# Optimization experiments

Measured on AMD Instinct MI355X. Metric: run time of the kernel, lower is better.

Reference implementation:

```python
"""Hybrid parallel-head-group decoder trunk (Hymba-style integration), DEPTH layers.

Each layer: adaLN(c) -> pre-RMSNorm -> ONE combined input projection whose columns are
partitioned into three head groups (multi-head latent attention, Conformer convolution
module, chunked causal spatial-gating MLP), each with its own SiLU gate path ->
concatenation over head groups -> ONE output projection -> post-RMSNorm -> adaLN-gated
residual add.

Inputs:  x (BATCH, SEQ, D_MODEL) f32, c (BATCH, D_MODEL) f32, positions (BATCH, SEQ) int32,
         per-layer parameters stacked along a leading DEPTH axis.
Output:  (BATCH, SEQ, D_MODEL)
"""
import jax, jax.numpy as jnp
from jax import lax
import numpy as np

D_MODEL = 1024
BATCH = 4
SEQ = 8192
DEPTH = 2

D_MIX = D_MODEL
NORM_EPS = 1e-6
ATT_HEADS = 4
QK_NOPE_DIM = 128
QK_ROPE_DIM = 64
V_HEAD_DIM = 128
ATT_WIDTH = ATT_HEADS * V_HEAD_DIM
Q_LORA_RANK = D_MODEL // 4
KV_LORA_RANK = D_MODEL // 8
ROPE_THETA = 10000.0
Q_BLOCK = 128
CONV_WIDTH = D_MIX // 4
CONV_KERNEL = 31
SGU_WIDTH = D_MIX // 4
SGU_GROUPS = 4
SGU_GROUP_DIM = SGU_WIDTH // SGU_GROUPS
SGU_CHUNK = 128
IN_SPLITS = (Q_LORA_RANK, KV_LORA_RANK, QK_ROPE_DIM, ATT_WIDTH,
             CONV_WIDTH, CONV_WIDTH, CONV_WIDTH,
             SGU_WIDTH, SGU_WIDTH, SGU_WIDTH)
D_IN = Q_LORA_RANK + KV_LORA_RANK + QK_ROPE_DIM + ATT_WIDTH + 3 * CONV_WIDTH + 3 * SGU_WIDTH


def rms_norm(x, g):
    xf = x.astype(jnp.float32)
    y = xf * lax.rsqrt(jnp.mean(xf * xf, axis=-1, keepdims=True) + NORM_EPS)
    return (y * g.astype(jnp.float32)).astype(x.dtype)


def layer_norm(x, g, b):
    xf = x.astype(jnp.float32)
    mu = jnp.mean(xf, axis=-1, keepdims=True)
    var = jnp.mean(jnp.square(xf - mu), axis=-1, keepdims=True)
    y = (xf - mu) * lax.rsqrt(var + NORM_EPS)
    return (y * g.astype(jnp.float32) + b.astype(jnp.float32)).astype(x.dtype)


def apply_rope(x, cos, sin):
    half = x.shape[-1] // 2
    x1, x2 = x[..., :half], x[..., half:]
    return jnp.concatenate([x1 * cos - x2 * sin, x2 * cos + x1 * sin], axis=-1)


def mla_mixer(q_lat, kv_lat, k_rope, positions, q_norm_g, w_uq, kv_norm_g, w_ukv):
    """Causal multi-head latent attention; returns (B, S, ATT_WIDTH)."""
    B, S, _ = q_lat.shape
    q = (rms_norm(q_lat, q_norm_g) @ w_uq).reshape(B, S, ATT_HEADS, QK_NOPE_DIM + QK_ROPE_DIM)
    q_nope, q_rope = q[..., :QK_NOPE_DIM], q[..., QK_NOPE_DIM:]
    kv = (rms_norm(kv_lat, kv_norm_g) @ w_ukv).reshape(B, S, ATT_HEADS, QK_NOPE_DIM + V_HEAD_DIM)
    k_nope, v = kv[..., :QK_NOPE_DIM], kv[..., QK_NOPE_DIM:]
    inv_freq = ROPE_THETA ** (-jnp.arange(0, QK_ROPE_DIM, 2, dtype=jnp.float32) / QK_ROPE_DIM)
    ang = positions.astype(jnp.float32)[..., None] * inv_freq
    cos, sin = jnp.cos(ang).astype(q.dtype), jnp.sin(ang).astype(q.dtype)
    q_rope = apply_rope(q_rope, cos[:, :, None, :], sin[:, :, None, :])
    k_rope = apply_rope(k_rope, cos, sin)
    scale = (QK_NOPE_DIM + QK_ROPE_DIM) ** -0.5
    nb = S // Q_BLOCK
    qn_blocks = q_nope.reshape(B, nb, Q_BLOCK, ATT_HEADS, QK_NOPE_DIM).transpose(1, 0, 2, 3, 4)
    qr_blocks = q_rope.reshape(B, nb, Q_BLOCK, ATT_HEADS, QK_ROPE_DIM).transpose(1, 0, 2, 3, 4)
    k_pos = jnp.arange(S)

    def one_block(args):
        qn, qr, blk = args
        s = (jnp.einsum('bqhd,bkhd->bhqk', qn, k_nope)
             + jnp.einsum('bqhr,bkr->bhqk', qr, k_rope)).astype(jnp.float32) * scale
        q_pos = blk * Q_BLOCK + jnp.arange(Q_BLOCK)
        s = jnp.where(k_pos[None, :] <= q_pos[:, None], s, -jnp.inf)
        p = jax.nn.softmax(s, axis=-1).astype(v.dtype)
        return jnp.einsum('bhqk,bkhd->bqhd', p, v)

    out = lax.map(one_block, (qn_blocks, qr_blocks, jnp.arange(nb)))
    return out.transpose(1, 0, 2, 3, 4).reshape(B, S, ATT_WIDTH)


def conv_mixer(a, b, conv_w, conv_b, ln_g, ln_b, w_pw2):
    """Conformer conv module: GLU -> causal depthwise conv(31) -> LayerNorm -> swish -> pointwise."""
    h = a * jax.nn.sigmoid(b)
    h = lax.conv_general_dilated(
        h, conv_w[:, None, :].astype(h.dtype), window_strides=(1,),
        padding=[(CONV_KERNEL - 1, 0)],
        dimension_numbers=('NWC', 'WIO', 'NWC'),
        feature_group_count=CONV_WIDTH) + conv_b
    h = jax.nn.silu(layer_norm(h, ln_g, ln_b))
    return h @ w_pw2


def sgu_mixer(u, v, ln_g, ln_b, w_s, b_s):
    """gMLP spatial gating in causal chunks of SGU_CHUNK positions: u * (W_s v + b)."""
    u = jax.nn.gelu(u, approximate=False)
    v = layer_norm(jax.nn.gelu(v, approximate=False), ln_g, ln_b)
    B, S, _ = v.shape
    nc = S // SGU_CHUNK
    v = v.reshape(B, nc, SGU_CHUNK, SGU_GROUPS, SGU_GROUP_DIM)
    causal = jnp.tril(jnp.ones((SGU_CHUNK, SGU_CHUNK), dtype=bool))
    w = jnp.where(causal[None], w_s, jnp.zeros_like(w_s))
    sv = jnp.einsum('gts,bnsgc->bntgc', w, v) + b_s.T[None, None, :, :, None]
    return u * sv.reshape(B, S, SGU_WIDTH)


def hybrid_layer(x, c, positions, w_ada, b_ada, g_pre, g_post, w_in, q_norm_g, w_uq,
                 kv_norm_g, w_ukv, conv_w, conv_b, conv_ln_g, conv_ln_b, w_pw2,
                 sgu_ln_g, sgu_ln_b, w_s, b_s, w_out):
    mod = jax.nn.silu(c) @ w_ada + b_ada
    shift, scale, gate = jnp.split(mod, 3, axis=-1)
    h = rms_norm(x, g_pre) * (1 + scale[:, None, :]) + shift[:, None, :]
    z = h @ w_in
    (q_lat, kv_lat, k_rope, g_att, conv_a, conv_b_in, g_conv,
     sgu_u, sgu_v, g_sgu) = jnp.split(z, np.cumsum(IN_SPLITS)[:-1].tolist(), axis=-1)
    y_att = mla_mixer(q_lat, kv_lat, k_rope, positions, q_norm_g, w_uq, kv_norm_g, w_ukv)
    y_conv = conv_mixer(conv_a, conv_b_in, conv_w, conv_b, conv_ln_g, conv_ln_b, w_pw2)
    y_sgu = sgu_mixer(sgu_u, sgu_v, sgu_ln_g, sgu_ln_b, w_s, b_s)
    y = jnp.concatenate([y_att * jax.nn.silu(g_att),
                         y_conv * jax.nn.silu(g_conv),
                         y_sgu * jax.nn.silu(g_sgu)], axis=-1) @ w_out
    return x + gate[:, None, :] * rms_norm(y, g_post)


def setup_inputs(seed: int = 0) -> dict:
    key = jax.random.key(seed)
    ks = jax.random.split(key, 32)
    f32 = jnp.float32
    L = DEPTH

    def nrm(k, shape, s):
        return jax.random.normal(k, shape, f32) * s

    def gain(k, shape):
        return 1.0 + 0.02 * jax.random.normal(k, shape, f32)

    b_ada = jnp.concatenate([nrm(ks[3], (L, D_MODEL), 0.02),
                             nrm(ks[4], (L, D_MODEL), 0.02),
                             gain(ks[5], (L, D_MODEL))], axis=-1)
    return {
        "x": jax.random.normal(ks[0], (BATCH, SEQ, D_MODEL), f32),
        "c": jax.random.normal(ks[1], (BATCH, D_MODEL), f32),
        "positions": jnp.tile(jnp.arange(SEQ, dtype=jnp.int32)[None, :], (BATCH, 1)),
        "w_ada": nrm(ks[2], (L, D_MODEL, 3 * D_MODEL), 0.1 * D_MODEL ** -0.5),
        "b_ada": b_ada,
        "g_pre": gain(ks[6], (L, D_MODEL)),
        "g_post": gain(ks[7], (L, D_MODEL)),
        "w_in": nrm(ks[8], (L, D_MODEL, D_IN), D_MODEL ** -0.5),
        "q_norm_g": gain(ks[9], (L, Q_LORA_RANK)),
        "w_uq": nrm(ks[10], (L, Q_LORA_RANK, ATT_HEADS * (QK_NOPE_DIM + QK_ROPE_DIM)), Q_LORA_RANK ** -0.5),
        "kv_norm_g": gain(ks[11], (L, KV_LORA_RANK)),
        "w_ukv": nrm(ks[12], (L, KV_LORA_RANK, ATT_HEADS * (QK_NOPE_DIM + V_HEAD_DIM)), KV_LORA_RANK ** -0.5),
        "conv_w": nrm(ks[13], (L, CONV_KERNEL, CONV_WIDTH), CONV_KERNEL ** -0.5),
        "conv_b": nrm(ks[14], (L, CONV_WIDTH), 0.02),
        "conv_ln_g": gain(ks[15], (L, CONV_WIDTH)),
        "conv_ln_b": nrm(ks[16], (L, CONV_WIDTH), 0.02),
        "w_pw2": nrm(ks[17], (L, CONV_WIDTH, CONV_WIDTH), CONV_WIDTH ** -0.5),
        "sgu_ln_g": gain(ks[18], (L, SGU_WIDTH)),
        "sgu_ln_b": nrm(ks[19], (L, SGU_WIDTH), 0.02),
        "w_s": nrm(ks[20], (L, SGU_GROUPS, SGU_CHUNK, SGU_CHUNK), SGU_CHUNK ** -0.5),
        "b_s": gain(ks[21], (L, SGU_GROUPS, SGU_CHUNK)),
        "w_out": nrm(ks[22], (L, D_MIX, D_MODEL), D_MIX ** -0.5),
    }


def reference(x, c, positions, w_ada, b_ada, g_pre, g_post, w_in, q_norm_g, w_uq,
              kv_norm_g, w_ukv, conv_w, conv_b, conv_ln_g, conv_ln_b, w_pw2,
              sgu_ln_g, sgu_ln_b, w_s, b_s, w_out):
    for l in range(DEPTH):
        x = hybrid_layer(x, c, positions, w_ada[l], b_ada[l], g_pre[l], g_post[l], w_in[l],
                         q_norm_g[l], w_uq[l], kv_norm_g[l], w_ukv[l], conv_w[l], conv_b[l],
                         conv_ln_g[l], conv_ln_b[l], w_pw2[l], sgu_ln_g[l], sgu_ln_b[l],
                         w_s[l], b_s[l], w_out[l])
    return x
```

## Files before the change

### kernel.hip

```cpp
#include <hip/hip_runtime.h>
#include <hip/hip_cooperative_groups.h>
#include <cstdio>
#include <cstdint>
namespace cg = cooperative_groups;

#ifndef MK_N_LAUNCHES
#define MK_N_LAUNCHES 1
#endif

#define LAS __attribute__((address_space(3)))
#ifndef PROBE_MASK
#define PROBE_MASK 0
#endif
#ifndef PHMASK
#define PHMASK 0xff
#endif
#define PHEN(k) (((PHMASK) >> (k)) & 1)
typedef unsigned short bf16_t;
typedef short bf16x8 __attribute__((ext_vector_type(8)));
typedef short s16x4 __attribute__((ext_vector_type(4)));
typedef float f32x2 __attribute__((ext_vector_type(2)));
typedef float f32x4 __attribute__((ext_vector_type(4)));
typedef float f32x16 __attribute__((ext_vector_type(16)));
typedef unsigned u32x2 __attribute__((ext_vector_type(2)));
// ... 158 lines not shown
        cur = nxt; cA = nA; cB = nB; ++ui;
        if (wr == 1) PG8_BAR;
    }
    PG8_WAIT_V(0);
    PG8_BAR;
#undef PG8_SA
#undef PG8_SB
#undef PG8_STAGE
#undef PG8_LDA
#undef PG8_LDB
#undef PG8_MMA
#undef PG8_WAIT_V
#undef PG8_WAIT_L
#undef PG8_BAR
#undef PG8_SCHED
}
}

__host__ __device__ __forceinline__ int v_st(int k, int c) { const int kk = (k & ~0xC) | ((k & 4) << 1) | ((k & 8) >> 1); return ((kk >> 3) * 4 + (c >> 5)) * 512 + ((kk & 7) * 32 + (c & 31)) * 2; }
__device__ __forceinline__ int v_rd_base(int lane) { return ((lane & 3) << 3) | (((lane >> 2) & 3) << 6) | (((lane >> 4) & 1) << 5) | (((lane >> 5) & 1) << 8); }
constexpr int v_rd_off(int d0, int ks, int half) { return d0 * 512 + ks * 4096 + half * 2048; }
__device__ __forceinline__ int crow(int r, int hi) { return (r & 3) + 8 * (r >> 2) + 4 * hi; }

enum { EM_Z = 0, EM_F32 = 1, EM_Q = 2, EM_KV = 3, EM_PW2 = 4 };
struct EpiAll {
    static constexpr bool PERM = true;
    int mode; int ldc; void* p0; const void* p1; const void* p2;
    __device__ __forceinline__ void operator()(const f32x4 (&acc)[2][2][4][2], const pg8::Unit& u, int wr, int wc, int fr, int fq) const {
        const int row0 = u.pm * 256 + wr * 64 + fr, col0 = u.pn * 256 + wc * 32 + 8 * fq;
        if (mode == EM_Z) {
            bf16_t* O = (bf16_t*)p0;
#pragma unroll
            for (int ai = 0; ai < 2; ++ai)
#pragma unroll
                for (int m = 0; m < 4; ++m) { bf16_t* rowp = O + (size_t)(row0 + ai * 128 + m * 16) * ldc + col0;
#pragma unroll
                    for (int bj = 0; bj < 2; ++bj) { const f32x4 v0 = acc[ai][bj][m][0], v1 = acc[ai][bj][m][1];
                        u32x4 w; w.x = cvtpk(v0[0], v0[1]); w.y = cvtpk(v0[2], v0[3]); w.z = cvtpk(v1[0], v1[1]); w.w = cvtpk(v1[2], v1[3]);
                        *(u32x4*)(rowp + bj * 128) = w; } }
        } else if (mode == EM_F32) {
            float* C = (float*)p0;
#pragma unroll
            for (int ai = 0; ai < 2; ++ai)
#pragma unroll
                for (int m = 0; m < 4; ++m) { float* rowp = C + (size_t)(row0 + ai * 128 + m * 16) * ldc + col0;
#pragma unroll
                    for (int bj = 0; bj < 2; ++bj)
#pragma unroll
                        for (int n = 0; n < 2; ++n) *(f32x4*)(rowp + bj * 128 + n * 4) = acc[ai][bj][m][n]; }
        } else if (mode == EM_Q) {
            bf16_t* Q = (bf16_t*)p0; const float* cs = (const float*)p1; const float* sn = (const float*)p2;
#pragma unroll
            for (int ai = 0; ai < 2; ++ai)
#pragma unroll
                for (int m = 0; m < 4; ++m) { const int tok = row0 + ai * 128 + m * 16, b = tok >> 13, s = tok & 8191;
#pragma unroll
                    for (int bj = 0; bj < 2; ++bj) { f32x4 v0 = acc[ai][bj][m][0], v1 = acc[ai][bj][m][1]; const int n = col0 + bj * 128;
                        bf16_t* dst;
                        if (u.pn < 2) { const int h = n >> 7, d = n & 127; dst = Q + ((size_t)((b * NH + h) * SEQ + s)) * DQK + d; }
                        else { const int n2 = n - 512, h = n2 >> 6, w = n2 & 63, i0 = w >> 1;
                            const f32x4 c4 = *(const f32x4*)(cs + (size_t)tok * 32 + i0), s4 = *(const f32x4*)(sn + (size_t)tok * 32 + i0);
                            f32x4 a0, a1;
// ... 8 lines not shown
        } else if (mode == EM_KV) {
            unsigned char* KN = (unsigned char*)p0; unsigned char* VI = (unsigned char*)p1;
#pragma unroll
            for (int ai = 0; ai < 2; ++ai)
#pragma unroll
                for (int m = 0; m < 4; ++m) { const int tok = row0 + ai * 128 + m * 16, b = tok >> 13, s = tok & 8191;
#pragma unroll
                    for (int bj = 0; bj < 2; ++bj) { const f32x4 v0 = acc[ai][bj][m][0], v1 = acc[ai][bj][m][1]; const int n = (col0 + bj * 128) & 511;
                        const int h = n >> 7, d = n & 127;
                        const size_t tbase = ((size_t)((b * NH + h) * (SEQ / 64) + (s >> 6))) * 16384;
                        unsigned char* dst = (u.pn < 2) ? KN + tbase + (d >> 3) * 1024 + (s & 63) * 16 : VI + tbase + v_st(s & 63, d);
                        u32x4 wv; wv.x = cvtpk(v0[0], v0[1]); wv.y = cvtpk(v0[2], v0[3]); wv.z = cvtpk(v1[0], v1[1]); wv.w = cvtpk(v1[2], v1[3]);
                        *(u32x4*)dst = wv; } }
        } else {
            bf16_t* YCAT = (bf16_t*)p0; const bf16_t* Z = (const bf16_t*)p1;
#pragma unroll
            for (int ai = 0; ai < 2; ++ai)
#pragma unroll
                for (int m = 0; m < 4; ++m) { const int tok = row0 + ai * 128 + m * 16;
#pragma unroll
                    for (int bj = 0; bj < 2; ++bj) { const f32x4 v0 = acc[ai][bj][m][0], v1 = acc[ai][bj][m][1]; const int c = col0 + bj * 128;
                        const u32x4 g = *(const u32x4*)(Z + (size_t)tok * DINP + ZC_GC + c);
                        u32x4 wv;
                        wv.x = cvtpk(v0[0] * siluf_(lo_bf(g.x)), v0[1] * siluf_(hi_bf(g.x))); wv.y = cvtpk(v0[2] * siluf_(lo_bf(g.y)), v0[3] * siluf_(hi_bf(g.y)));
                        wv.z = cvtpk(v1[0] * siluf_(lo_bf(g.z)), v1[1] * siluf_(hi_bf(g.z))); wv.w = cvtpk(v1[2] * siluf_(lo_bf(g.w)), v1[3] * siluf_(hi_bf(g.w)));
                        *(u32x4*)(YCAT + (size_t)tok * DM + 512 + c) = wv; } }
        }
    }
};

namespace att {
constexpr int SLOT = 40960, NSLOT = 3, VOFF = 24576, LDS_WS = NSLOT * SLOT;
constexpr float THR = 8.f;
#define SBAR() __builtin_amdgcn_sched_barrier(0)
__device__ __forceinline__ void glds16(const void* gsrc, unsigned lds_dst) { unsigned keep;
    asm volatile("s_mov_b32 %0, m0\n\ts_mov_b32 m0, %2\n\ts_nop 0\n\tglobal_load_lds_dwordx4 %1, off\n\ts_mov_b32 m0, %0" : "=&s"(keep) : "v"(gsrc), "s"(lds_dst) : "memory"); }

__device__ __forceinline__ void pv_tile(f32x16* o, int vb, bf16x8 pa0, bf16x8 pa1, bf16x8 pa2, bf16x8 pa3) {
#define TRRD(dst, off) asm volatile("ds_read_b64_tr_b16 %0, %1 offset:%2" : "=&v"(dst) : "v"(vb), "i"(off) : "memory")
#define PV_D0(d0) do { s16x4 l0, l1, l2, l3, h0, h1, h2, h3; constexpr int b_ = v_rd_off(d0, 0, 0); \
        TRRD(l0, b_); TRRD(h0, b_ + 2048); TRRD(l1, b_ + 4096); TRRD(h1, b_ + 6144); TRRD(l2, b_ + 8192); TRRD(h2, b_ + 10240); TRRD(l3, b_ + 12288); TRRD(h3, b_ + 14336); \
        asm volatile("s_waitcnt lgkmcnt(0)" ::: "memory"); SBAR(); \
        o[d0] = __builtin_amdgcn_mfma_f32_32x32x16_bf16(pa0, (bf16x8){l0[0], l0[1], l0[2], l0[3], h0[0], h0[1], h0[2], h0[3]}, o[d0], 0, 0, 0); \
        o[d0] = __builtin_amdgcn_mfma_f32_32x32x16_bf16(pa1, (bf16x8){l1[0], l1[1], l1[2], l1[3], h1[0], h1[1], h1[2], h1[3]}, o[d0], 0, 0, 0); \
        o[d0] = __builtin_amdgcn_mfma_f32_32x32x16_bf16(pa2, (bf16x8){l2[0], l2[1], l2[2], l2[3], h2[0], h2[1], h2[2], h2[3]}, o[d0], 0, 0, 0); \
        o[d0] = __builtin_amdgcn_mfma_f32_32x32x16_bf16(pa3, (bf16x8){l3[0], l3[1], l3[2], l3[3], h3[0], h3[1], h3[2], h3[3]}, o[d0], 0, 0, 0); } while (0)
    PV_D0(0); PV_D0(1); PV_D0(2); PV_D0(3);
#undef PV_D0
// ... 82 lines not shown
        for (int r = 0; r < 16; ++r) ps += p1[r];
        { auto rr = __builtin_amdgcn_permlane32_swap(__float_as_uint(ps), __float_as_uint(ps), false, false);
          ps = __uint_as_float(rr[0]) + __uint_as_float(rr[1]); }
        l_run = l_run * alpha + ps;
        bf16x8 pa0, pa1, pa2, pa3;
#define PK4(P, B_, OUT) do { unsigned a0 = cvtpk(P[B_ + 0], P[B_ + 1]), a1 = cvtpk(P[B_ + 2], P[B_ + 3]); \
        unsigned b0 = cvtpk(P[B_ + 4], P[B_ + 5]), b1 = cvtpk(P[B_ + 6], P[B_ + 7]); \
        auto r0 = __builtin_amdgcn_permlane32_swap(a0, b0, false, false); auto r1 = __builtin_amdgcn_permlane32_swap(a1, b1, false, false); \
        u32x4 w = {r0[0], r1[0], r0[1], r1[1]}; OUT = *reinterpret_cast<bf16x8*>(&w); } while (0)
        PK4(p0, 0, pa0); PK4(p0, 8, pa1); PK4(p1, 0, pa2); PK4(p1, 8, pa3);
#undef PK4
        SBAR();
        pv_tile(o, vb0 + sl_cur, pa0, pa1, pa2, pa3);
        { const int tmp = sl_cur; sl_cur = sl_n1; sl_n1 = sl_n2; sl_n2 = tmp; }
    }
    if (hi == 0) wsf[32 + r32] = l_run;
    asm volatile("s_waitcnt lgkmcnt(0)" ::: "memory");
    const size_t mrow0 = (size_t)b * SEQ + q0 + wid * 32;
#pragma unroll
    for (int r = 0; r < 16; ++r) { const int orow = crow(r, hi); const float rl = 1.f / wsf[32 + orow]; const size_t m = mrow0 + orow;
#pragma unroll
        for (int d0 = 0; d0 < 4; ++d0) { const int col = h * DV + d0 * 32 + r32;
            const float g = bf2f(Z[m * DINP + ZC_GATT + col]);
            const float v = o[d0][r] * rl * siluf_(g);
            const float vn = xor1_f(v);
            if ((r32 & 1) == 0) *(unsigned*)(YCAT + m * DM + col) = cvtpk(v, vn); } }
    asm volatile("s_waitcnt vmcnt(0) lgkmcnt(0)\n\ts_barrier" ::: "memory");
#undef DMA_TILE
}

__device__ __forceinline__ void attn_unit3(int b, int h, int qb, const bf16_t* Q, const unsigned char* KN, const unsigned char* KR, const unsigned char* VI,
                                           const bf16_t* Z, bf16_t* YCAT, char* shm, const int tid) {
    const int lane = tid & 63, r32 = lane & 31, hi = lane >> 5; const int wid = __builtin_amdgcn_readfirstlane(tid >> 6);
    const int q0 = qb * 256, NT = 4 * (qb + 1);
    const int bh = b * NH + h;
    const unsigned lds0 = (unsigned)(uintptr_t)shm;
    LAS float* wsf = (LAS float*)((LAS char*)shm + LDS_WS) + wid * 64;
    LAS float* wsh = wsf + 4 * hi;
    const unsigned char* knsrc = KN + (size_t)bh * (SEQ / 64) * 16384 + wid * 1024 + lane * 16;
    const unsigned char* krsrc = KR + (size_t)b * (SEQ / 64) * 8192 + wid * 1024 + lane * 16;
    const unsigned char* vsrc = VI + (size_t)bh * (SEQ / 64) * 16384 + wid * 1024 + lane * 16;
#define DMA_TILE(t, slot) do { const unsigned d_ = (unsigned)__builtin_amdgcn_readfirstlane(lds0 + (slot) + wid * 1024); \
        glds16(knsrc + (size_t)(t) * 16384, d_); glds16(knsrc + (size_t)(t) * 16384 + 8192, d_ + 8192); glds16(krsrc + (size_t)(t) * 8192, d_ + 16384); \
        glds16(vsrc + (size_t)(t) * 16384, d_ + VOFF); glds16(vsrc + (size_t)(t) * 16384 + 8192, d_ + VOFF + 8192); } while (0)
    const bf16_t* Qw = Q + ((size_t)(bh * SEQ + q0 + wid * 32 + r32)) * DQK;
    bf16x8 qr[12];
#pragma unroll
// ... 104 lines not shown
#pragma unroll
      for (int j = 0; j < 16; j += 2) RMC2(sA, j);
      ROWMAX_FIN(mx0, mx0, pmaxN); DECIDE(pmaxN); }
    for (int T = 0; T < NT; ++T) {
        HSTEP(sA, sB, T, 0, T, 1, true, false);
        const bool more = T + 1 < NT;
        if (more) {
            asm volatile("s_waitcnt vmcnt(0) lgkmcnt(0)\n\ts_barrier" ::: "memory");
        }
        HSTEP(sB, sA, T, 1, T + 1, 0, more, (T + 2 < NT));
        { const int tmp_ = sl_cur; sl_cur = sl_n1; sl_n1 = sl_n2; sl_n2 = tmp_; }
    }
    if (hi == 0) wsf[32 + r32] = l_run;
    asm volatile("s_waitcnt lgkmcnt(0)" ::: "memory");
    { int r32e = r32, hie = hi; asm volatile("" : "+v"(r32e), "+v"(hie));
      const LAS float* wse = wsf + 32 + 4 * hie;
      const size_t mrow0 = (size_t)b * SEQ + q0 + wid * 32 + 4 * hie;
      const bf16_t* zp = Z + mrow0 * DINP + ZC_GATT + h * DV + r32e; bf16_t* yp = YCAT + mrow0 * DM + h * DV + r32e;
#pragma unroll
      for (int r = 0; r < 16; ++r) { const int cr = (r & 3) + 8 * (r >> 2); const float rl = __builtin_amdgcn_rcpf(wse[cr]);
#pragma unroll
          for (int d0 = 0; d0 < 4; ++d0) {
              const float g = bf2f(zp[(size_t)cr * DINP + d0 * 32]);
              const float v = o[d0][r] * rl * siluf_(g);
              const float vn = xor1_f(v);
              if ((r32e & 1) == 0) *(unsigned*)(yp + (size_t)cr * DM + d0 * 32) = cvtpk(v, vn); } } }
    asm volatile("s_waitcnt vmcnt(0) lgkmcnt(0)\n\ts_barrier" ::: "memory");
#undef DMA_TILE
#undef DMAP
#undef MF
#undef KLD1
#undef MASKH
#undef ROWMAX_FIN
#undef DECIDE
#undef PK4
#undef SMC2
#undef SMFIN
#undef TRRD
#undef TRRD4
#undef VF
#undef LGK
#undef RMC2
#undef RMC4
#undef HSTEP
}
#undef SBAR
}
// ... 50 lines not shown
            __builtin_amdgcn_fence(__ATOMIC_ACQUIRE, "agent");
            xb_add(&bar[XB_XGEN(b.x)], 1u);
            asm volatile("s_waitcnt vmcnt(0)" ::: "memory");
        } else {
            XB_SPIN(xb_ld(&bar[XB_XGEN(b.x)]) == gen, bar);
            __builtin_amdgcn_fence(__ATOMIC_ACQUIRE, "agent");
            asm volatile("s_waitcnt vmcnt(0)" ::: "memory");
        }
    }
    __syncthreads();
}

__device__ __forceinline__ float ada_val(const float* adap, const float* bada_l, int l, int b, int e) {
    float s = 0.f;
#pragma unroll
    for (int kc = 0; kc < 16; ++kc) s += adap[((size_t)(kc * 2 + l) * 4 + b) * 3072 + e];
    return s + bada_l[e];
}
struct Args { const void* in[22]; float* out; unsigned char* ws; int ph_lo, ph_hi; };
enum { I_X = 0, I_C, I_POS, I_WADA, I_BADA, I_GPRE, I_GPOST, I_WIN, I_QNG, I_WUQ, I_KVNG, I_WUKV, I_CONVW, I_CONVB, I_CLNG, I_CLNB, I_WPW2, I_SLNG, I_SLNB, I_WS, I_BS, I_WOUT };
constexpr int N_PHASES = 2 + 6 * NLAYER;

__device__ __forceinline__ int wmap(int mat, int n) {
    if (mat == 0) return n < 448 ? n : (n < 512 ? -1 : n - 64);
    if (mat == 2) { if (n < 512) return (n >> 7) * DQK + (n & 127); const int n2 = n - 512, h = n2 >> 6, w = n2 & 63; return h * DQK + DNOPE + 32 * (w & 1) + (w >> 1); }
    if (mat == 3) { const int h = (n & 511) >> 7, d = n & 127; return h * 256 + (n >= 512 ? 128 : 0) + d; }
    return n;
}
__device__ __forceinline__ void transpose_item(const float* W, int Nsrc, bf16_t* WT, int Kd, int mat, LAS float* scr, int kb, int nb, int lane) {
    const int k0 = 64 * kb, n0 = 32 * nb; const int src = wmap(mat, n0 + (lane & 31));
#pragma unroll 8
    for (int i = 0; i < 32; ++i) { const int kk = 2 * i + (lane >> 5); scr[kk * 33 + (lane & 31)] = src >= 0 ? W[(size_t)(k0 + kk) * Nsrc + src] : 0.f; }
    asm volatile("s_waitcnt lgkmcnt(0)" ::: "memory");
    const int c = lane & 7;
#pragma unroll
    for (int j = 0; j < 4; ++j) { const int n = (lane >> 3) + 8 * j; const LAS float* s = scr + (8 * c) * 33 + n;
        u32x4 o; o.x = cvtpk(s[0 * 33], s[1 * 33]); o.y = cvtpk(s[2 * 33], s[3 * 33]); o.z = cvtpk(s[4 * 33], s[5 * 33]); o.w = cvtpk(s[6 * 33], s[7 * 33]);
        *(u32x4*)(WT + (size_t)(n0 + n) * Kd + k0 + 8 * c) = o; }
    asm volatile("s_waitcnt lgkmcnt(0)" ::: "memory");
}

__global__ void __launch_bounds__(NTHREADS, 2) hymba_fwd(Args args) {
    extern __shared__ __attribute__((aligned(16))) unsigned char lds[];
    typedef const __attribute__((address_space(4))) Args* KArgP;
    cg::grid_group grid = cg::this_grid();
    const int ph_lo = args.ph_lo, ph_hi = args.ph_hi;
    const int wave_s = __builtin_amdgcn_readfirstlane(threadIdx.x >> 6);
// ... 78 lines not shown
                f32x4 pa[4], pb[4];
#pragma unroll
                for (int j = 0; j < 4; ++j) { const int c = 4 * lane + 256 * j;
                    pb[j] = *(const f32x4*)(mod + (size_t)b * 3072 + c);
                    pa[j] = *(const f32x4*)(gp + c) * (*(const f32x4*)(mod + (size_t)b * 3072 + DM + c) + 1.f); }
#pragma unroll
                for (int k = 0; k < 4; ++k) { float ss = 0.f;
#pragma unroll
                    for (int j = 0; j < 4; ++j) ss += (v[k][j].x * v[k][j].x + v[k][j].y * v[k][j].y) + (v[k][j].z * v[k][j].z + v[k][j].w * v[k][j].w);
                    const float rstd = rsqrtf(wave_sum(ss) * (1.f / DM) + EPS);
                    u32x2* o8 = (u32x2*)(Hb + (size_t)(m0 + k) * DM) + lane;
#pragma unroll
                    for (int j = 0; j < 4; ++j) { const f32x4 hv = (v[k][j] * rstd) * pa[j] + pb[j];
                        u32x2 w; w.x = cvtpk(hv.x, hv.y); w.y = cvtpk(hv.z, hv.w); o8[64 * j] = w; } }
            }
        } else {
            const int l = (ph - 2) / 6, sub = (ph - 2) % 6;
            const int ngemm = (sub == 0 || sub == 4) ? 1 : (sub == 2 ? 3 : 0);
#pragma nounroll
            for (int gi_ = 0; gi_ < ngemm * (1 + ((PROBE_MASK >> 8) & 1)) && PHEN(2); ++gi_) {
                const int gi = gi_ % ngemm;
                TID_HERE(); PHASE_ROOTS();
                pg8::Gemm g; EpiAll E; int Nn, cc = bx;
                if (sub == 0) { g = pg8::Gemm{Hb, (const bf16_t*)(ws + WS_WIN) + (size_t)l * DINP * DM, MTOK, DINP, DM, DM, DM}; Nn = DINP; E = EpiAll{EM_Z, DINP, Zb, nullptr, nullptr}; }
                else if (sub == 4) { g = pg8::Gemm{YCAT, (const bf16_t*)(ws + WS_WOUT) + (size_t)l * DM * DM, MTOK, DM, DM, DM, DM}; Nn = DM; E = EpiAll{EM_Z, DM, Y16, nullptr, nullptr}; }
                else if (gi == 0) { g = pg8::Gemm{QLN, (const bf16_t*)(ws + WS_WUQ) + (size_t)l * 768 * 256, MTOK, 768, 256, 256, 256}; Nn = 768; E = EpiAll{EM_Q, 0, Qb, cs_t, sn_t}; }
                else if (gi == 1) { g = pg8::Gemm{CONVH, (const bf16_t*)(ws + WS_WPW2) + (size_t)l * CW * CW, MTOK, CW, CW, CW, CW}; Nn = CW; cc = (bx + G / 2) % G; E = EpiAll{EM_PW2, 0, YCAT, Zb, nullptr}; }
                else { g = pg8::Gemm{KVLN, (const bf16_t*)(ws + WS_WUKV) + (size_t)l * 1024 * 256, MTOK, 1024, 256, 256, 256}; Nn = 1024; E = EpiAll{EM_KV, 0, KNb, VIb, nullptr}; }
                pg8::StaticOrder S; S.init(MTOK, Nn, G, cc);
                pg8::gemm_phase<EpiAll>((LAS unsigned char*)lds, g, S, E, tid);
            }
            if (sub == 0) {
            } else if (sub == 1 && PHEN(3)) {
                TID_HERE(); PHASE_ROOTS();
                const float* qng = (const float*)ARG(I_QNG) + l * QLR; const float* kvng = (const float*)ARG(I_KVNG) + l * KVLR;
                const float* cw = (const float*)ARG(I_CONVW) + (size_t)l * CK * CW; const float* cb = (const float*)ARG(I_CONVB) + l * CW;
                const float* clg = (const float*)ARG(I_CLNG) + l * CW; const float* clb = (const float*)ARG(I_CLNB) + l * CW;
                const float* slg = (const float*)ARG(I_SLNG) + l * SW; const float* slb = (const float*)ARG(I_SLNB) + l * SW;
                LAS float* glu = (LAS float*)lds;
                LAS float* cvo = (LAS float*)(lds + 63488);
                LAS bf16_t* sgv = (LAS bf16_t*)(lds + 63488 + 32768);
                for (int tt = vcu; tt < MTOK / 32; tt += G) {
                    const int b = tt >> 8, s0 = (tt & 255) * 32; const size_t m0 = (size_t)b * SEQ + s0;
#pragma unroll
                    for (int pass = 0; pass < 4; ++pass) { const int r = pass * 16 + (tid >> 5), c8 = (tid & 31) * 8;
                        if (r < 62) { const int s = s0 - 30 + r; f32x4 g0 = {0.f, 0.f, 0.f, 0.f}, g1 = {0.f, 0.f, 0.f, 0.f};
                            if (s >= 0) { const bf16_t* zr = Zb + ((size_t)b * SEQ + s) * DINP;
                                const u32x4 a = *(const u32x4*)(zr + ZC_CA + c8), g = *(const u32x4*)(zr + ZC_CB + c8);
                                g0[0] = lo_bf(a.x) * sigmoidf_(lo_bf(g.x)); g0[1] = hi_bf(a.x) * sigmoidf_(hi_bf(g.x)); g0[2] = lo_bf(a.y) * sigmoidf_(lo_bf(g.y)); g0[3] = hi_bf(a.y) * sigmoidf_(hi_bf(g.y));
                                g1[0] = lo_bf(a.z) * sigmoidf_(lo_bf(g.z)); g1[1] = hi_bf(a.z) * sigmoidf_(hi_bf(g.z)); g1[2] = lo_bf(a.w) * sigmoidf_(lo_bf(g.w)); g1[3] = hi_bf(a.w) * sigmoidf_(hi_bf(g.w)); }
                            *(LAS f32x4*)(glu + r * 256 + c8) = g0; *(LAS f32x4*)(glu + r * 256 + c8 + 4) = g1; } }
                    for (int i = 0; i < 4; ++i) { const int tl = 4 * wave + i; const size_t m = m0 + tl; const int s = s0 + tl; const bf16_t* zr = Zb + m * DINP;
                        {
                            const u32x2 z = *(const u32x2*)(zr + ZC_Q + 4 * lane); const float x0 = lo_bf(z.x), x1 = hi_bf(z.x), x2 = lo_bf(z.y), x3 = hi_bf(z.y);
                            const float rstd = rsqrtf(wave_sum((x0 * x0 + x1 * x1) + (x2 * x2 + x3 * x3)) * (1.f / QLR) + EPS);
                            const f32x4 g = *(const f32x4*)(qng + 4 * lane);
                            u32x2 w; w.x = cvtpk(x0 * rstd * g.x, x1 * rstd * g.y); w.y = cvtpk(x2 * rstd * g.z, x3 * rstd * g.w);
                            *(u32x2*)(QLN + m * 256 + 4 * lane) = w; }
                        {
                            float x0 = 0.f, x1 = 0.f, x2 = 0.f, x3 = 0.f;
                            if (lane < 32) { const u32x2 z = *(const u32x2*)(zr + ZC_KV + 4 * lane); x0 = lo_bf(z.x); x1 = hi_bf(z.x); x2 = lo_bf(z.y); x3 = hi_bf(z.y); }
                            const float rstd = rsqrtf(wave_sum((x0 * x0 + x1 * x1) + (x2 * x2 + x3 * x3)) * (1.f / KVLR) + EPS);
                            const f32x4 g = *(const f32x4*)(kvng + 4 * (lane & 31));
                            u32x2 w; w.x = cvtpk(x0 * rstd * g.x, x1 * rstd * g.y); w.y = cvtpk(x2 * rstd * g.z, x3 * rstd * g.w);
                            *(u32x2*)(KVLN + m * 256 + 4 * lane) = w; }
                        if (lane < 32) {
                            const float x1 = bf2f(zr[ZC_KR + lane]), x2 = bf2f(zr[ZC_KR + 32 + lane]);
                            const float c = cs_t[m * 32 + lane], sn = sn_t[m * 32 + lane];
                            const size_t off = ((size_t)(b * (SEQ / 64) + (s >> 6))) * 8192 + (lane >> 2) * 1024 + (s & 63) * 16 + (lane & 3) * 4;
                            *(unsigned*)(KRb + off) = cvtpk(x1 * c - x2 * sn, x2 * c + x1 * sn); }
                        {
                            const u32x2 z = *(const u32x2*)(zr + ZC_SV + 4 * lane);
                            const float x0 = geluf_(lo_bf(z.x)), x1 = geluf_(hi_bf(z.x)), x2 = geluf_(lo_bf(z.y)), x3 = geluf_(hi_bf(z.y));
                            const float mean = wave_sum((x0 + x1) + (x2 + x3)) * (1.f / SW);
                            const float d0 = x0 - mean, d1 = x1 - mean, d2 = x2 - mean, d3 = x3 - mean;
                            const float rstd = rsqrtf(wave_sum((d0 * d0 + d1 * d1) + (d2 * d2 + d3 * d3)) * (1.f / SW) + EPS);
                            const f32x4 g = *(const f32x4*)(slg + 4 * lane), bb = *(const f32x4*)(slb + 4 * lane);
                            u32x2 w; w.x = cvtpk(d0 * rstd * g.x + bb.x, d1 * rstd * g.y + bb.y); w.y = cvtpk(d2 * rstd * g.z + bb.z, d3 * rstd * g.w + bb.w);
                            *(LAS u32x2*)(sgv + tl * 256 + 4 * lane) = w; }
                    }
                    __syncthreads();
                    { const int c = tid & 255, half = tid >> 8; float w[CK];
#pragma unroll
                      for (int j = 0; j < CK; ++j) w[j] = cw[j * CW + c];
                      const float bias = cb[c];
                      for (int g4 = 0; g4 < 4; ++g4) { const int tb = 16 * half + 4 * g4; float v[34];
#pragma unroll
                          for (int k = 0; k < 34; ++k) v[k] = glu[(tb + k) * 256 + c];
#pragma unroll
                          for (int i = 0; i < 4; ++i) { float a = bias;
#pragma unroll
                              for (int j = 0; j < CK; ++j) a += w[j] * v[i + j];
                              cvo[(tb + i) * 256 + c] = a; } } }
                    __syncthreads();
                    for (int i = 0; i < 4; ++i) { const int tl = 4 * wave + i; const size_t m = m0 + tl;
                        const f32x4 xv = *(const LAS f32x4*)(cvo + tl * 256 + 4 * lane);
                        const float mean = wave_sum((xv.x + xv.y) + (xv.z + xv.w)) * (1.f / CW);
                        const float d0 = xv.x - mean, d1 = xv.y - mean, d2 = xv.z - mean, d3 = xv.w - mean;
                        const float rstd = rsqrtf(wave_sum((d0 * d0 + d1 * d1) + (d2 * d2 + d3 * d3)) * (1.f / CW) + EPS);
                        const f32x4 g = *(const f32x4*)(clg + 4 * lane), bb = *(const f32x4*)(clb + 4 * lane);
                        u32x2 w; w.x = cvtpk(siluf_(d0 * rstd * g.x + bb.x), siluf_(d1 * rstd * g.y + bb.y)); w.y = cvtpk(siluf_(d2 * rstd * g.z + bb.z), siluf_(d3 * rstd * g.w + bb.w));
                        *(u32x2*)(CONVH + m * 256 + 4 * lane) = w; }
                    { const int c = tid & 255, half = tid >> 8; unsigned pk[8];
#pragma unroll
                      for (int k = 0; k < 8; ++k) { const unsigned lo = sgv[(16 * half + 2 * k) * 256 + c], hi2 = sgv[(16 * half + 2 * k + 1) * 256 + c]; pk[k] = lo | (hi2 << 16); }
                      bf16_t* dst = SGVT + ((size_t)(m0 >> 7) * 256 + c) * 128 + (s0 & 127) + 16 * half;
                      *(u32x4*)dst = (u32x4){pk[0], pk[1], pk[2], pk[3]}; *(u32x4*)(dst + 8) = (u32x4){pk[4], pk[5], pk[6], pk[7]}; }
                    __syncthreads();
                }
            } else if (sub == 2 && PHEN(4)) {
                TID_HERE(); PHASE_ROOTS();
                { const bf16_t* WsM = (const bf16_t*)(ws + WS_WSM) + (size_t)l * SG * SCH * SCH; const float* bs = (const float*)ARG(I_BS) + l * SG * SCH;
                  const int r32 = lane & 31, hi = lane >> 5, gq = wave >> 1, th = wave & 1;
                  constexpr int UP = 528;
                  LAS unsigned char* ub = (LAS unsigned char*)lds;
                  for (int ck_ = vcu; ck_ < (MTOK / SCH) * (1 + ((PROBE_MASK >> 9) & 1)); ck_ += G) { const int ck = ck_ % (MTOK / SCH);
                      const size_t mc = (size_t)ck * SCH;
                      const bf16_t* Wb = WsM + ((size_t)gq * SCH + 64 * th + r32) * SCH + 8 * hi;
                      const bf16_t* Vb = SGVT + ((size_t)ck * 256 + gq * 64 + r32) * SCH + 8 * hi;
                      bf16x8 wf[2][4], vf[2][4];
#pragma unroll
                      for (int ks = 0; ks < 4; ++ks) { wf[0][ks] = *(const bf16x8*)(Wb + 16 * ks); wf[1][ks] = *(const bf16x8*)(Wb + 32 * SCH + 16 * ks);
                                                       vf[0][ks] = *(const bf16x8*)(Vb + 16 * ks); vf[1][ks] = *(const bf16x8*)(Vb + 32 * SCH + 16 * ks); }
#pragma unroll
                      for (int p = 0; p < 8; ++p) { const int idx = p * NTHREADS + tid, t = idx >> 5, c8 = (idx & 31) * 8;
                          const u32x4 uu = *(const u32x4*)(Zb + (mc + t) * DINP + ZC_SU + c8), gg = *(const u32x4*)(Zb + (mc + t) * DINP + ZC_GS + c8);
                          u32x4 o;
                          o.x = cvtpk(geluf_(lo_bf(uu.x)) * siluf_(lo_bf(gg.x)), geluf_(hi_bf(uu.x)) * siluf_(hi_bf(gg.x)));
                          o.y = cvtpk(geluf_(lo_bf(uu.y)) * siluf_(lo_bf(gg.y)), geluf_(hi_bf(uu.y)) * siluf_(hi_bf(gg.y)));
                          o.z = cvtpk(geluf_(lo_bf(uu.z)) * siluf_(lo_bf(gg.z)), geluf_(hi_bf(uu.z)) * siluf_(hi_bf(gg.z)));
                          o.w = cvtpk(geluf_(lo_bf(uu.w)) * siluf_(lo_bf(gg.w)), geluf_(hi_bf(uu.w)) * siluf_(hi_bf(gg.w)));
                          *(LAS u32x4*)(ub + t * UP + c8 * 2) = o; }
                      f32x16 acc[2][2];
#pragma unroll
                      for (int a = 0; a < 2; ++a)
#pragma unroll
                          for (int bq = 0; bq < 2; ++bq) acc[a][bq] = f32x16{};
#pragma unroll
                      for (int kh = 0; kh < 2; ++kh) {
#pragma unroll
                          for (int ks = 0; ks < 4; ++ks) {
                              acc[0][0] = __builtin_amdgcn_mfma_f32_32x32x16_bf16(vf[0][ks], wf[0][ks], acc[0][0], 0, 0, 0);
                              acc[0][1] = __builtin_amdgcn_mfma_f32_32x32x16_bf16(vf[0][ks], wf[1][ks], acc[0][1], 0, 0, 0);
                              acc[1][0] = __builtin_amdgcn_mfma_f32_32x32x16_bf16(vf[1][ks], wf[0][ks], acc[1][0], 0, 0, 0);
                              acc[1][1] = __builtin_amdgcn_mfma_f32_32x32x16_bf16(vf[1][ks], wf[1][ks], acc[1][1], 0, 0, 0);
                          }
                          if (kh == 0) {
#pragma unroll
                              for (int ks = 0; ks < 4; ++ks) { wf[0][ks] = *(const bf16x8*)(Wb + 64 + 16 * ks); wf[1][ks] = *(const bf16x8*)(Wb + 32 * SCH + 64 + 16 * ks);
                                                               vf[0][ks] = *(const bf16x8*)(Vb + 64 + 16 * ks); vf[1][ks] = *(const bf16x8*)(Vb + 32 * SCH + 64 + 16 * ks); }
                          }
                      }
                      __syncthreads();
#pragma unroll
// ... 102 lines not shown
```

Before: 1.840 ms.

## Fuse gate activations into input-projection epilogue and prefetch conv-phase loads

The input-projection GEMM gets a new epilogue mode. It applies the SiLU gates and the GLU sigmoid and GELU*SiLU pairings directly on the accumulators, and the weight columns are remapped so that paired columns land in the same tile. Downstream consumers (attention output, pw2 epilogue, SGU staging) then read activated values instead of recomputing the transcendentals. Separately, the conv/norm phase now software-prefetches the next tile's Z rows into registers and hoists the per-channel conv weights and norm gains out of the loop. The cost is more register pressure and a tighter coupling of column layout between phases.

```diff
diff --git a/kernel.hip b/kernel.hip
--- a/kernel.hip
+++ b/kernel.hip
@@ -204,7 +204,7 @@
 constexpr int v_rd_off(int d0, int ks, int half) { return d0 * 512 + ks * 4096 + half * 2048; }
 __device__ __forceinline__ int crow(int r, int hi) { return (r & 3) + 8 * (r >> 2) + 4 * hi; }
 
-enum { EM_Z = 0, EM_F32 = 1, EM_Q = 2, EM_KV = 3, EM_PW2 = 4 };
+enum { EM_Z = 0, EM_F32 = 1, EM_Q = 2, EM_KV = 3, EM_PW2 = 4, EM_Z1 = 5 };
 struct EpiAll {
     static constexpr bool PERM = true;
     int mode; int ldc; void* p0; const void* p1; const void* p2;
@@ -220,6 +220,31 @@
                     for (int bj = 0; bj < 2; ++bj) { const f32x4 v0 = acc[ai][bj][m][0], v1 = acc[ai][bj][m][1];
                         u32x4 w; w.x = cvtpk(v0[0], v0[1]); w.y = cvtpk(v0[2], v0[3]); w.z = cvtpk(v1[0], v1[1]); w.w = cvtpk(v1[2], v1[3]);
                         *(u32x4*)(rowp + bj * 128) = w; } }
+        } else if (mode == EM_Z1) {
+            bf16_t* O = (bf16_t*)p0; const int pn = u.pn;
+            const bool paired = (pn == 4) | (pn == 5) | (pn == 7) | (pn == 9), gate = (pn == 2) | (pn == 3) | (pn == 6);
+            const int pcol = (pn == 4 ? 1024 : pn == 5 ? 1152 : pn == 7 ? 1792 : 1920) + wc * 32 + 8 * fq;
+#pragma unroll
+            for (int ai = 0; ai < 2; ++ai)
+#pragma unroll
+                for (int m = 0; m < 4; ++m) { bf16_t* rowb = O + (size_t)(row0 + ai * 128 + m * 16) * ldc;
+                    if (paired) { const f32x4 a0 = acc[ai][0][m][0], a1 = acc[ai][0][m][1], b0 = acc[ai][1][m][0], b1 = acc[ai][1][m][1]; f32x4 r0, r1;
+                        if (pn < 6) {
+#pragma unroll
+                            for (int e = 0; e < 4; ++e) { r0[e] = a0[e] * sigmoidf_(b0[e]); r1[e] = a1[e] * sigmoidf_(b1[e]); } }
+                        else {
+#pragma unroll
+                            for (int e = 0; e < 4; ++e) { r0[e] = geluf_(a0[e]) * siluf_(b0[e]); r1[e] = geluf_(a1[e]) * siluf_(b1[e]); } }
+                        u32x4 w; w.x = cvtpk(r0[0], r0[1]); w.y = cvtpk(r0[2], r0[3]); w.z = cvtpk(r1[0], r1[1]); w.w = cvtpk(r1[2], r1[3]);
+                        *(u32x4*)(rowb + pcol) = w; }
+                    else {
+#pragma unroll
+                        for (int bj = 0; bj < 2; ++bj) { f32x4 v0 = acc[ai][bj][m][0], v1 = acc[ai][bj][m][1];
+                            if (gate) {
+#pragma unroll
+                                for (int e = 0; e < 4; ++e) { v0[e] = siluf_(v0[e]); v1[e] = siluf_(v1[e]); } }
+                            u32x4 w; w.x = cvtpk(v0[0], v0[1]); w.y = cvtpk(v0[2], v0[3]); w.z = cvtpk(v1[0], v1[1]); w.w = cvtpk(v1[2], v1[3]);
+                            *(u32x4*)(rowb + col0 + bj * 128) = w; } } }
         } else if (mode == EM_F32) {
             float* C = (float*)p0;
 #pragma unroll
@@ -274,8 +299,8 @@
                     for (int bj = 0; bj < 2; ++bj) { const f32x4 v0 = acc[ai][bj][m][0], v1 = acc[ai][bj][m][1]; const int c = col0 + bj * 128;
                         const u32x4 g = *(const u32x4*)(Z + (size_t)tok * DINP + ZC_GC + c);
                         u32x4 wv;
-                        wv.x = cvtpk(v0[0] * siluf_(lo_bf(g.x)), v0[1] * siluf_(hi_bf(g.x))); wv.y = cvtpk(v0[2] * siluf_(lo_bf(g.y)), v0[3] * siluf_(hi_bf(g.y)));
-                        wv.z = cvtpk(v1[0] * siluf_(lo_bf(g.z)), v1[1] * siluf_(hi_bf(g.z))); wv.w = cvtpk(v1[2] * siluf_(lo_bf(g.w)), v1[3] * siluf_(hi_bf(g.w)));
+                        wv.x = cvtpk(v0[0] * lo_bf(g.x), v0[1] * hi_bf(g.x)); wv.y = cvtpk(v0[2] * lo_bf(g.y), v0[3] * hi_bf(g.y));
+                        wv.z = cvtpk(v1[0] * lo_bf(g.z), v1[1] * hi_bf(g.z)); wv.w = cvtpk(v1[2] * lo_bf(g.w), v1[3] * hi_bf(g.w));
                         *(u32x4*)(YCAT + (size_t)tok * DM + 512 + c) = wv; } }
         }
     }
@@ -404,7 +429,7 @@
 #pragma unroll
         for (int d0 = 0; d0 < 4; ++d0) { const int col = h * DV + d0 * 32 + r32;
             const float g = bf2f(Z[m * DINP + ZC_GATT + col]);
-            const float v = o[d0][r] * rl * siluf_(g);
+            const float v = o[d0][r] * rl * g;
             const float vn = xor1_f(v);
             if ((r32 & 1) == 0) *(unsigned*)(YCAT + m * DM + col) = cvtpk(v, vn); } }
     asm volatile("s_waitcnt vmcnt(0) lgkmcnt(0)\n\ts_barrier" ::: "memory");
@@ -555,7 +580,7 @@
 #pragma unroll
           for (int d0 = 0; d0 < 4; ++d0) {
               const float g = bf2f(zp[(size_t)cr * DINP + d0 * 32]);
-              const float v = o[d0][r] * rl * siluf_(g);
+              const float v = o[d0][r] * rl * g;
               const float vn = xor1_f(v);
               if ((r32e & 1) == 0) *(unsigned*)(yp + (size_t)cr * DM + d0 * 32) = cvtpk(v, vn); } } }
     asm volatile("s_waitcnt vmcnt(0) lgkmcnt(0)\n\ts_barrier" ::: "memory");
@@ -652,7 +677,12 @@
 constexpr int N_PHASES = 2 + 6 * NLAYER;
 
 __device__ __forceinline__ int wmap(int mat, int n) {
-    if (mat == 0) return n < 448 ? n : (n < 512 ? -1 : n - 64);
+    if (mat == 0) {
+        if (n < 448) return n; if (n < 512) return -1;
+        const int t = n >> 8, j = n & 127, second = (n >> 7) & 1;
+        if (t == 4 || t == 5) return (second ? 1216 : 960) + (t - 4) * 128 + j;
+        if (t == 7 || t == 9) return (second ? 2240 : 1728) + (t == 9 ? 128 : 0) + j;
+        return n - 64; }
     if (mat == 2) { if (n < 512) return (n >> 7) * DQK + (n & 127); const int n2 = n - 512, h = n2 >> 6, w = n2 & 63; return h * DQK + DNOPE + 32 * (w & 1) + (w >> 1); }
     if (mat == 3) { const int h = (n & 511) >> 7, d = n & 127; return h * 256 + (n >= 512 ? 128 : 0) + d; }
     return n;
@@ -777,7 +807,7 @@
                 const int gi = gi_ % ngemm;
                 TID_HERE(); PHASE_ROOTS();
                 pg8::Gemm g; EpiAll E; int Nn, cc = bx;
-                if (sub == 0) { g = pg8::Gemm{Hb, (const bf16_t*)(ws + WS_WIN) + (size_t)l * DINP * DM, MTOK, DINP, DM, DM, DM}; Nn = DINP; E = EpiAll{EM_Z, DINP, Zb, nullptr, nullptr}; }
+                if (sub == 0) { g = pg8::Gemm{Hb, (const bf16_t*)(ws + WS_WIN) + (size_t)l * DINP * DM, MTOK, DINP, DM, DM, DM}; Nn = DINP; E = EpiAll{EM_Z1, DINP, Zb, nullptr, nullptr}; }
                 else if (sub == 4) { g = pg8::Gemm{YCAT, (const bf16_t*)(ws + WS_WOUT) + (size_t)l * DM * DM, MTOK, DM, DM, DM, DM}; Nn = DM; E = EpiAll{EM_Z, DM, Y16, nullptr, nullptr}; }
                 else if (gi == 0) { g = pg8::Gemm{QLN, (const bf16_t*)(ws + WS_WUQ) + (size_t)l * 768 * 256, MTOK, 768, 256, 256, 256}; Nn = 768; E = EpiAll{EM_Q, 0, Qb, cs_t, sn_t}; }
                 else if (gi == 1) { g = pg8::Gemm{CONVH, (const bf16_t*)(ws + WS_WPW2) + (size_t)l * CW * CW, MTOK, CW, CW, CW, CW}; Nn = CW; cc = (bx + G / 2) % G; E = EpiAll{EM_PW2, 0, YCAT, Zb, nullptr}; }
@@ -795,57 +825,63 @@
                 LAS float* glu = (LAS float*)lds;
                 LAS float* cvo = (LAS float*)(lds + 63488);
                 LAS bf16_t* sgv = (LAS bf16_t*)(lds + 63488 + 32768);
+                float cwv[CK];
+#pragma unroll
+                for (int j = 0; j < CK; ++j) cwv[j] = cw[j * CW + (tid & 255)];
+                const float cbias = cb[tid & 255];
+                const f32x4 clg4 = *(const f32x4*)(clg + 4 * lane), clb4 = *(const f32x4*)(clb + 4 * lane);
+                u32x4 ga[4]; u32x2 zq[4], zkv[4], zsv[4]; unsigned short zk1[4], zk2[4]; float rc[4], rs[4];
+#define P2A_LOAD(tt_) do { const int b_ = (tt_) >> 8, s0_ = ((tt_) & 255) * 32; const size_t m0_ = (size_t)b_ * SEQ + s0_; \
+                    _Pragma("unroll") for (int pass = 0; pass < 4; ++pass) { const int r = pass * 16 + (tid >> 5), c8 = (tid & 31) * 8; const int s = s0_ - 30 + r; \
+                        ga[pass] = *(const u32x4*)(Zb + ((size_t)b_ * SEQ + (s >= 0 ? (r < 62 ? s : s0_) : 0)) * DINP + ZC_CA + c8); \
+                        if (r >= 62 || s < 0) ga[pass] = (u32x4){0u, 0u, 0u, 0u}; } \
+                    _Pragma("unroll") for (int i = 0; i < 4; ++i) { const size_t m = m0_ + 4 * wave + i; const bf16_t* zr = Zb + m * DINP; \
+                        zq[i] = *(const u32x2*)(zr + ZC_Q + 4 * lane); zkv[i] = *(const u32x2*)(zr + ZC_KV + 4 * (lane & 31)); zsv[i] = *(const u32x2*)(zr + ZC_SV + 4 * lane); \
+                        zk1[i] = zr[ZC_KR + (lane & 31)]; zk2[i] = zr[ZC_KR + 32 + (lane & 31)]; rc[i] = cs_t[m * 32 + (lane & 31)]; rs[i] = sn_t[m * 32 + (lane & 31)]; } } while (0)
+                P2A_LOAD(vcu < MTOK / 32 ? vcu : 0);
                 for (int tt = vcu; tt < MTOK / 32; tt += G) {
                     const int b = tt >> 8, s0 = (tt & 255) * 32; const size_t m0 = (size_t)b * SEQ + s0;
+                    const f32x4 gq4 = *(const f32x4*)(qng + 4 * lane), gkv4 = *(const f32x4*)(kvng + 4 * (lane & 31)), gs4 = *(const f32x4*)(slg + 4 * lane), bs4 = *(const f32x4*)(slb + 4 * lane);
 #pragma unroll
                     for (int pass = 0; pass < 4; ++pass) { const int r = pass * 16 + (tid >> 5), c8 = (tid & 31) * 8;
-                        if (r < 62) { const int s = s0 - 30 + r; f32x4 g0 = {0.f, 0.f, 0.f, 0.f}, g1 = {0.f, 0.f, 0.f, 0.f};
-                            if (s >= 0) { const bf16_t* zr = Zb + ((size_t)b * SEQ + s) * DINP;
-                                const u32x4 a = *(const u32x4*)(zr + ZC_CA + c8), g = *(const u32x4*)(zr + ZC_CB + c8);
-                                g0[0] = lo_bf(a.x) * sigmoidf_(lo_bf(g.x)); g0[1] = hi_bf(a.x) * sigmoidf_(hi_bf(g.x)); g0[2] = lo_bf(a.y) * sigmoidf_(lo_bf(g.y)); g0[3] = hi_bf(a.y) * sigmoidf_(hi_bf(g.y));
-                                g1[0] = lo_bf(a.z) * sigmoidf_(lo_bf(g.z)); g1[1] = hi_bf(a.z) * sigmoidf_(hi_bf(g.z)); g1[2] = lo_bf(a.w) * sigmoidf_(lo_bf(g.w)); g1[3] = hi_bf(a.w) * sigmoidf_(hi_bf(g.w)); }
-                            *(LAS f32x4*)(glu + r * 256 + c8) = g0; *(LAS f32x4*)(glu + r * 256 + c8 + 4) = g1; } }
-                    for (int i = 0; i < 4; ++i) { const int tl = 4 * wave + i; const size_t m = m0 + tl; const int s = s0 + tl; const bf16_t* zr = Zb + m * DINP;
+                        if (r < 62) { const u32x4 a = ga[pass];
+                            *(LAS f32x4*)(glu + r * 256 + c8) = (f32x4){lo_bf(a.x), hi_bf(a.x), lo_bf(a.y), hi_bf(a.y)}; *(LAS f32x4*)(glu + r * 256 + c8 + 4) = (f32x4){lo_bf(a.z), hi_bf(a.z), lo_bf(a.w), hi_bf(a.w)}; } }
+#pragma unroll
+                    for (int i = 0; i < 4; ++i) { const int tl = 4 * wave + i; const size_t m = m0 + tl; const int s = s0 + tl;
                         {
-                            const u32x2 z = *(const u32x2*)(zr + ZC_Q + 4 * lane); const float x0 = lo_bf(z.x), x1 = hi_bf(z.x), x2 = lo_bf(z.y), x3 = hi_bf(z.y);
+                            const u32x2 z = zq[i]; const float x0 = lo_bf(z.x), x1 = hi_bf(z.x), x2 = lo_bf(z.y), x3 = hi_bf(z.y);
                             const float rstd = rsqrtf(wave_sum((x0 * x0 + x1 * x1) + (x2 * x2 + x3 * x3)) * (1.f / QLR) + EPS);
-                            const f32x4 g = *(const f32x4*)(qng + 4 * lane);
-                            u32x2 w; w.x = cvtpk(x0 * rstd * g.x, x1 * rstd * g.y); w.y = cvtpk(x2 * rstd * g.z, x3 * rstd * g.w);
+                            u32x2 w; w.x = cvtpk(x0 * rstd * gq4.x, x1 * rstd * gq4.y); w.y = cvtpk(x2 * rstd * gq4.z, x3 * rstd * gq4.w);
                             *(u32x2*)(QLN + m * 256 + 4 * lane) = w; }
                         {
-                            float x0 = 0.f, x1 = 0.f, x2 = 0.f, x3 = 0.f;
-                            if (lane < 32) { const u32x2 z = *(const u32x2*)(zr + ZC_KV + 4 * lane); x0 = lo_bf(z.x); x1 = hi_bf(z.x); x2 = lo_bf(z.y); x3 = hi_bf(z.y); }
+                            const u32x2 z = zkv[i]; const bool lo32 = lane < 32;
+                            const float x0 = lo32 ? lo_bf(z.x) : 0.f, x1 = lo32 ? hi_bf(z.x) : 0.f, x2 = lo32 ? lo_bf(z.y) : 0.f, x3 = lo32 ? hi_bf(z.y) : 0.f;
                             const float rstd = rsqrtf(wave_sum((x0 * x0 + x1 * x1) + (x2 * x2 + x3 * x3)) * (1.f / KVLR) + EPS);
-                            const f32x4 g = *(const f32x4*)(kvng + 4 * (lane & 31));
-                            u32x2 w; w.x = cvtpk(x0 * rstd * g.x, x1 * rstd * g.y); w.y = cvtpk(x2 * rstd * g.z, x3 * rstd * g.w);
+                            u32x2 w; w.x = cvtpk(x0 * rstd * gkv4.x, x1 * rstd * gkv4.y); w.y = cvtpk(x2 * rstd * gkv4.z, x3 * rstd * gkv4.w);
                             *(u32x2*)(KVLN + m * 256 + 4 * lane) = w; }
                         if (lane < 32) {
-                            const float x1 = bf2f(zr[ZC_KR + lane]), x2 = bf2f(zr[ZC_KR + 32 + lane]);
-                            const float c = cs_t[m * 32 + lane], sn = sn_t[m * 32 + lane];
+                            const float x1 = bf2f(zk1[i]), x2 = bf2f(zk2[i]); const float c = rc[i], sn = rs[i];
                             const size_t off = ((size_t)(b * (SEQ / 64) + (s >> 6))) * 8192 + (lane >> 2) * 1024 + (s & 63) * 16 + (lane & 3) * 4;
                             *(unsigned*)(KRb + off) = cvtpk(x1 * c - x2 * sn, x2 * c + x1 * sn); }
                         {
-                            const u32x2 z = *(const u32x2*)(zr + ZC_SV + 4 * lane);
+                            const u32x2 z = zsv[i];
                             const float x0 = geluf_(lo_bf(z.x)), x1 = geluf_(hi_bf(z.x)), x2 = geluf_(lo_bf(z.y)), x3 = geluf_(hi_bf(z.y));
                             const float mean = wave_sum((x0 + x1) + (x2 + x3)) * (1.f / SW);
                             const float d0 = x0 - mean, d1 = x1 - mean, d2 = x2 - mean, d3 = x3 - mean;
                             const float rstd = rsqrtf(wave_sum((d0 * d0 + d1 * d1) + (d2 * d2 + d3 * d3)) * (1.f / SW) + EPS);
-                            const f32x4 g = *(const f32x4*)(slg + 4 * lane), bb = *(const f32x4*)(slb + 4 * lane);
-                            u32x2 w; w.x = cvtpk(d0 * rstd * g.x + bb.x, d1 * rstd * g.y + bb.y); w.y = cvtpk(d2 * rstd * g.z + bb.z, d3 * rstd * g.w + bb.w);
+                            u32x2 w; w.x = cvtpk(d0 * rstd * gs4.x + bs4.x, d1 * rstd * gs4.y + bs4.y); w.y = cvtpk(d2 * rstd * gs4.z + bs4.z, d3 * rstd * gs4.w + bs4.w);
                             *(LAS u32x2*)(sgv + tl * 256 + 4 * lane) = w; }
                     }
                     __syncthreads();
-                    { const int c = tid & 255, half = tid >> 8; float w[CK];
-#pragma unroll
-                      for (int j = 0; j < CK; ++j) w[j] = cw[j * CW + c];
-                      const float bias = cb[c];
+                    { const int tn = tt + G; P2A_LOAD(tn < MTOK / 32 ? tn : tt); }
+                    { const int c = tid & 255, half = tid >> 8;
                       for (int g4 = 0; g4 < 4; ++g4) { const int tb = 16 * half + 4 * g4; float v[34];
 #pragma unroll
                           for (int k = 0; k < 34; ++k) v[k] = glu[(tb + k) * 256 + c];
 #pragma unroll
-                          for (int i = 0; i < 4; ++i) { float a = bias;
-#pragma unroll
-                              for (int j = 0; j < CK; ++j) a += w[j] * v[i + j];
+                          for (int i = 0; i < 4; ++i) { float a = cbias;
+#pragma unroll
+                              for (int j = 0; j < CK; ++j) a += cwv[j] * v[i + j];
                               cvo[(tb + i) * 256 + c] = a; } } }
                     __syncthreads();
                     for (int i = 0; i < 4; ++i) { const int tl = 4 * wave + i; const size_t m = m0 + tl;
@@ -853,7 +889,7 @@
                         const float mean = wave_sum((xv.x + xv.y) + (xv.z + xv.w)) * (1.f / CW);
                         const float d0 = xv.x - mean, d1 = xv.y - mean, d2 = xv.z - mean, d3 = xv.w - mean;
                         const float rstd = rsqrtf(wave_sum((d0 * d0 + d1 * d1) + (d2 * d2 + d3 * d3)) * (1.f / CW) + EPS);
-                        const f32x4 g = *(const f32x4*)(clg + 4 * lane), bb = *(const f32x4*)(clb + 4 * lane);
+                        const f32x4 g = clg4, bb = clb4;
                         u32x2 w; w.x = cvtpk(siluf_(d0 * rstd * g.x + bb.x), siluf_(d1 * rstd * g.y + bb.y)); w.y = cvtpk(siluf_(d2 * rstd * g.z + bb.z), siluf_(d3 * rstd * g.w + bb.w));
                         *(u32x2*)(CONVH + m * 256 + 4 * lane) = w; }
                     { const int c = tid & 255, half = tid >> 8; unsigned pk[8];
@@ -863,6 +899,7 @@
                       *(u32x4*)dst = (u32x4){pk[0], pk[1], pk[2], pk[3]}; *(u32x4*)(dst + 8) = (u32x4){pk[4], pk[5], pk[6], pk[7]}; }
                     __syncthreads();
                 }
+#undef P2A_LOAD
             } else if (sub == 2 && PHEN(4)) {
                 TID_HERE(); PHASE_ROOTS();
                 { const bf16_t* WsM = (const bf16_t*)(ws + WS_WSM) + (size_t)l * SG * SCH * SCH; const float* bs = (const float*)ARG(I_BS) + l * SG * SCH;
@@ -879,12 +916,7 @@
                                                        vf[0][ks] = *(const bf16x8*)(Vb + 16 * ks); vf[1][ks] = *(const bf16x8*)(Vb + 32 * SCH + 16 * ks); }
 #pragma unroll
                       for (int p = 0; p < 8; ++p) { const int idx = p * NTHREADS + tid, t = idx >> 5, c8 = (idx & 31) * 8;
-                          const u32x4 uu = *(const u32x4*)(Zb + (mc + t) * DINP + ZC_SU + c8), gg = *(const u32x4*)(Zb + (mc + t) * DINP + ZC_GS + c8);
-                          u32x4 o;
-                          o.x = cvtpk(geluf_(lo_bf(uu.x)) * siluf_(lo_bf(gg.x)), geluf_(hi_bf(uu.x)) * siluf_(hi_bf(gg.x)));
-                          o.y = cvtpk(geluf_(lo_bf(uu.y)) * siluf_(lo_bf(gg.y)), geluf_(hi_bf(uu.y)) * siluf_(hi_bf(gg.y)));
-                          o.z = cvtpk(geluf_(lo_bf(uu.z)) * siluf_(lo_bf(gg.z)), geluf_(hi_bf(uu.z)) * siluf_(hi_bf(gg.z)));
-                          o.w = cvtpk(geluf_(lo_bf(uu.w)) * siluf_(lo_bf(gg.w)), geluf_(hi_bf(uu.w)) * siluf_(hi_bf(gg.w)));
+                          const u32x4 o = *(const u32x4*)(Zb + (mc + t) * DINP + ZC_SU + c8);
                           *(LAS u32x4*)(ub + t * UP + c8 * 2) = o; }
                       f32x16 acc[2][2];
 #pragma unroll
```

New measurement: 1.741 ms. 5.4% less time.
